# Kernel tuning notes

Hardware: AMD Instinct MI355X
Metric: run time of the kernel (lower is better)

Reference implementation:

```python
import math
import jax
import jax.numpy as jnp
from jax import lax
import numpy as np

D_MODEL = 1024
BATCH = 32
SEQ = 2048
DEPTH = 2

CTX_LEN = 256
GRID_W = 64

GLA_HEADS = 6
GLA_DK = 32
GLA_DV = 64
GLA_GATE_RANK = 16
GLA_TAU = 16.0
GLA_CHUNK = 64
NAT_HEADS = 4
NAT_DH = 64
NAT_WIN_R = 8
NAT_WIN_C = 16
RW_HEADS = 6
RW_DH = 64
RW_DECAY_RANK = 64
RW_A_RANK = 64
RW_GATE_RANK = 128
RW_GN_EPS = 64e-5
RW_DECAY_SCALE = math.exp(-0.5)

ROPE_BASE = 10000.0
LN_EPS = 1e-5

GLA_QK = GLA_HEADS * GLA_DK
GLA_V = GLA_HEADS * GLA_DV
NAT_W = NAT_HEADS * NAT_DH
RW_W = RW_HEADS * RW_DH
MIX_WIDTH = GLA_V + NAT_W + RW_W
FFN_HIDDEN = ((8 * D_MODEL + 3 * 256 - 1) // (3 * 256)) * 256

GLA_SIZES = (GLA_QK, GLA_QK, GLA_V, GLA_V, 2 * GLA_GATE_RANK)
NAT_SIZES = (NAT_W, NAT_W, NAT_W)
RW_SIZES = (RW_W, RW_W, RW_W, 2 * RW_DECAY_RANK, 2 * RW_A_RANK, RW_GATE_RANK)
GLA_COLS = 2 * GLA_QK + 2 * GLA_V + 2 * GLA_GATE_RANK
NAT_COLS = 3 * NAT_W
RW_COLS = 3 * RW_W + 2 * RW_DECAY_RANK + 2 * RW_A_RANK + RW_GATE_RANK
IN_COLS = GLA_COLS + NAT_COLS + RW_COLS


def split_cols(t, sizes):
    return jnp.split(t, [int(s) for s in np.cumsum(sizes)[:-1]], axis=-1)


def layer_norm(x, w, b):
    xf = x.astype(jnp.float32)
    mu = jnp.mean(xf, axis=-1, keepdims=True)
    var = jnp.mean(jnp.square(xf - mu), axis=-1, keepdims=True)
    return (xf - mu) * lax.rsqrt(var + LN_EPS) * w.astype(jnp.float32) + b.astype(jnp.float32)


def rms_norm(x, w):
    xf = x.astype(jnp.float32)
    return xf * lax.rsqrt(jnp.mean(jnp.square(xf), axis=-1, keepdims=True) + LN_EPS) * w.astype(jnp.float32)


def group_norm_heads(x, w, b):
    xf = x.astype(jnp.float32)
    mu = jnp.mean(xf, axis=-1, keepdims=True)
    var = jnp.mean(jnp.square(xf - mu), axis=-1, keepdims=True)
    y = (xf - mu) * lax.rsqrt(var + RW_GN_EPS)
    return y * w.reshape(RW_HEADS, RW_DH).astype(jnp.float32) + b.reshape(RW_HEADS, RW_DH).astype(jnp.float32)


def ada_modulation(cvec, w_mod, b_mod):
    m = jax.nn.silu(cvec) @ w_mod + b_mod
    return jnp.split(m, 6, axis=-1)


def axial_rope_tables(n_tok, dim):
    t = jnp.arange(n_tok, dtype=jnp.int32)
    row = (t // GRID_W).astype(jnp.float32)
    col = (t % GRID_W).astype(jnp.float32)
    n_freq = dim // 4
    inv = ROPE_BASE ** (-jnp.arange(n_freq, dtype=jnp.float32) / n_freq)
    ang = jnp.concatenate([row[:, None] * inv, col[:, None] * inv], axis=-1)
    return jnp.cos(ang), jnp.sin(ang)


def apply_rope(x, cos, sin):
    xf = x.astype(jnp.float32)
    x1, x2 = xf[..., 0::2], xf[..., 1::2]
    c, s = cos[:, None, :], sin[:, None, :]
    return jnp.stack([x1 * c - x2 * s, x1 * s + x2 * c], axis=-1).reshape(x.shape)


def gla_chunked(q, k, v, logd, s0, with_out=True):
    B, H, L, DK = q.shape
    DV = v.shape[-1]
    C = GLA_CHUNK
    N = L // C
    q, k, v = (t.astype(jnp.float32).reshape(B, H, N, C, t.shape[-1]) for t in (q, k, v))
    b = jnp.cumsum(logd.astype(jnp.float32).reshape(B, H, N, C, DK), axis=3)
    b_last = b[:, :, :, -1]
    chunk_kv = jnp.einsum('bhnck,bhncv->bhnkv', k * jnp.exp(b_last[:, :, :, None] - b), v)

    def step(S, inp):
        dec, kv = inp
        return dec[..., None] * S + kv, S

    s_final, s_start = lax.scan(step, s0, (jnp.moveaxis(jnp.exp(b_last), 2, 0), jnp.moveaxis(chunk_kv, 2, 0)))
    if not with_out:
        return None, s_final
    q_e = q * jnp.exp(b)
    k_e = k * jnp.exp(-b)
    lower = jnp.tril(jnp.ones((C, C), dtype=bool))
    att = jnp.where(lower, jnp.einsum('bhnik,bhnjk->bhnij', q_e, k_e), 0.0)
    o = (jnp.einsum('bhnij,bhnjv->bhniv', att, v)
         + jnp.einsum('bhnik,bhnkv->bhniv', q_e, jnp.moveaxis(s_start, 0, 2)))
    return o.reshape(B, H, L, DV), s_final


def gla_two_way(q, k, v, logd2, s0f, s0b, with_out=True):
    of, sf = gla_chunked(q, k, v, logd2[0], s0f, with_out)
    rev = lambda t: jnp.flip(t, axis=2)
    ob, sb = gla_chunked(rev(q), rev(k), rev(v), rev(logd2[1]), s0b, with_out)
    o = of + rev(ob) if with_out else None
    return o, sf, sb


def gla_group(parts_l, parts_c, gate_up, gate_b, norm_w, rope, ctx_out):
    def prep(parts, rope_tab):
        q, k, v, g, dn = parts
        B, L, _ = q.shape
        q = q.reshape(B, L, GLA_HEADS, GLA_DK)
        k = k.reshape(B, L, GLA_HEADS, GLA_DK)
        if rope_tab is not None:
            q = apply_rope(q, *rope_tab)
            k = apply_rope(k, *rope_tab)
        z = jnp.einsum('blgr,grk->gblk', dn.reshape(B, L, 2, GLA_GATE_RANK), gate_up) + gate_b[:, None, None, :]
        logd = jax.nn.log_sigmoid(z.astype(jnp.float32)) / GLA_TAU
        logd = logd.reshape(2, B, L, GLA_HEADS, GLA_DK).transpose(0, 1, 3, 2, 4)
        bhld = lambda t: jnp.swapaxes(t, 1, 2)
        return (bhld(q) * GLA_DK ** -0.5, bhld(k), bhld(v.reshape(B, L, GLA_HEADS, GLA_DV)), logd, g)

    def readout(o, g):
        o = jnp.swapaxes(o, 1, 2)
        B, L = o.shape[:2]
        gate = jax.nn.silu(g.reshape(B, L, GLA_HEADS, GLA_DV).astype(jnp.float32))
        return (rms_norm(o, norm_w) * gate).reshape(B, L, GLA_V)

    qc, kc, vc, dc, gc = prep(parts_c, None)
    s0 = jnp.zeros((qc.shape[0], GLA_HEADS, GLA_DK, GLA_DV), jnp.float32)
    oc, sf, sb = gla_two_way(qc, kc, vc, dc, s0, s0, ctx_out)
    ql, kl, vl, dl, gl = prep(parts_l, rope)
    ol, _, _ = gla_two_way(ql, kl, vl, dl, sf, sb)
    return readout(ol, gl), (readout(oc, gc) if ctx_out else None)


def nat_group(parts_l, parts_c, rpb, ctx_out):
    ql, kl, vl = (t.reshape(t.shape[0], t.shape[1], NAT_HEADS, NAT_DH) for t in parts_l)
    qc, kc, vc = (t.reshape(t.shape[0], t.shape[1], NAT_HEADS, NAT_DH) for t in parts_c)
    B, L = ql.shape[:2]
    R = L // GRID_W
    KR = min(NAT_WIN_R, R)
    KC = NAT_WIN_C
    scale = NAT_DH ** -0.5
    r_idx = jnp.arange(R)
    rows = jnp.clip(r_idx - KR // 2, 0, R - KR)[:, None] + jnp.arange(KR)[None, :]
    cq = jnp.arange(GRID_W)
    col0 = jnp.clip(cq - KC // 2, 0, GRID_W - KC)
    in_win = (cq[None, :] >= col0[:, None]) & (cq[None, :] < col0[:, None] + KC)
    dr = rows - r_idx[:, None] + NAT_WIN_R - 1
    dc = jnp.clip(cq[None, :] - cq[:, None], -(KC - 1), KC - 1) + KC - 1
    bias = rpb[:, dr][:, :, :, dc].transpose(0, 1, 3, 2, 4)

    qg = ql.reshape(B, R, GRID_W, NAT_HEADS, NAT_DH)
    kg = kl.reshape(B, R, GRID_W, NAT_HEADS, NAT_DH)[:, rows]
    vg = vl.reshape(B, R, GRID_W, NAT_HEADS, NAT_DH)[:, rows]
    s_loc = jnp.einsum('brqhd,brkwhd->bhrqkw', qg, kg).astype(jnp.float32) * scale + bias
    s_loc = jnp.where(in_win[:, None, :], s_loc, -jnp.inf)
    s_ctx = jnp.einsum('brqhd,bchd->bhrqc', qg, kc).astype(jnp.float32) * scale
    n_loc = KR * GRID_W
    s = jnp.concatenate([s_loc.reshape(B, NAT_HEADS, R, GRID_W, n_loc), s_ctx], axis=-1)
    p = jax.nn.softmax(s, axis=-1)
    p_loc = p[..., :n_loc].reshape(B, NAT_HEADS, R, GRID_W, KR, GRID_W)
    o = (jnp.einsum('bhrqkw,brkwhd->brqhd', p_loc, vg.astype(jnp.float32))
         + jnp.einsum('bhrqc,bchd->brqhd', p[..., n_loc:], vc.astype(jnp.float32)))
    out_l = o.reshape(B, L, NAT_W)
    if not ctx_out:
        return out_l, None
    sc = jnp.einsum('bihd,bjhd->bhij', qc, kc).astype(jnp.float32) * scale
    oc = jnp.einsum('bhij,bjhd->bihd', jax.nn.softmax(sc, axis=-1), vc.astype(jnp.float32))
    return out_l, oc.reshape(B, qc.shape[1], NAT_W)


def centred_shift(y, mu):
    pad = jnp.pad(y, ((0, 0), (1, 1), (0, 0)))
    return y + (0.5 * (pad[:, :-2] + pad[:, 2:]) - y) * mu


def rwkv7_scan(r, w, k, v, kk, a, s0):
    def step(S, inp):
        r_t, w_t, k_t, v_t, kk_t, a_t = inp
        sa = jnp.einsum('bhvk,bhk->bhv', S, -kk_t)
        S = (S * w_t[:, :, None, :] + sa[..., None] * (kk_t * a_t)[:, :, None, :]
             + v_t[..., None] * k_t[:, :, None, :])
        return S, jnp.einsum('bhvk,bhk->bhv', S, r_t)

    s_final, o = lax.scan(step, s0, tuple(jnp.moveaxis(t, 1, 0) for t in (r, w, k, v, kk, a)))
    return jnp.moveaxis(o, 0, 1), s_final


def rwkv_group(P_l, P_c, mu, w0, wd2, a0, wa2, wg2, k_k, k_a, r_k, gn_w, gn_b, ctx_out):
    def heads(t):
        return t.reshape(t.shape[:-1] + (RW_HEADS, RW_DH)).astype(jnp.float32)

    def prep(P):
        y = centred_shift(P, mu)
        r, k, v, dd, ad, gd = split_cols(y, RW_SIZES)
        B, L, _ = r.shape
        d = w0[:, None, None] + jnp.einsum('blgr,grc->gblc', jnp.tanh(dd.reshape(B, L, 2, RW_DECAY_RANK)), wd2)
        w = jnp.exp(-RW_DECAY_SCALE * jax.nn.sigmoid(d.astype(jnp.float32)))
        a = jax.nn.sigmoid((a0[:, None, None] + jnp.einsum('blgr,grc->gblc', ad.reshape(B, L, 2, RW_A_RANK), wa2)).astype(jnp.float32))
        g = jax.nn.sigmoid(gd) @ wg2
        kk = heads(k * k_k)
        kk = kk * lax.rsqrt(jnp.sum(kk * kk, axis=-1, keepdims=True) + 1e-12)
        kmod = k[None].astype(jnp.float32) * (1.0 + (a - 1.0) * k_a)
        return heads(r), heads(w), heads(kmod), heads(v), kk, heads(a), g

    def two_way(st, s0f, s0b):
        r, w, k, v, kk, a, _ = st
        of, sf = rwkv7_scan(r, w[0], k[0], v, kk, a[0], s0f)
        rev = lambda t: jnp.flip(t, axis=1)
        ob, sb = rwkv7_scan(rev(r), rev(w[1]), rev(k[1]), rev(v), rev(kk), rev(a[1]), s0b)
        return of + rev(ob), sf, sb

    def readout(o, st):
        r, _, k, v, _, _, g = st
        B, L = o.shape[:2]
# ... rest of the reference not shown
```

## Files before the change

kernel.hip:

```cpp
#include <hip/hip_runtime.h>
#include <hip/hip_cooperative_groups.h>
#include <cstdio>
#include <cstdint>
namespace cg = cooperative_groups;
namespace pg8 {
#define PG8_LAS __attribute__((address_space(3)))
typedef unsigned short bf16_t;
typedef short bf16x8 __attribute__((ext_vector_type(8)));
typedef float f32x4 __attribute__((ext_vector_type(4)));
typedef unsigned u32x4 __attribute__((ext_vector_type(4)));
constexpr int BM = 256, BK = 64, HALF = 128, HTB = HALF * BK * 2  , STAGE_BYTES = 8 * HTB, NXCD = 8, WGM = 8;

__host__ __device__ __forceinline__ int lds_byte(int r, int c) { const int st = (r >> 4) * 2 + (c >> 5), rr = r & 15, cc = c & 31, ob = rr * 64 + cc * 2; return st * 1024 + (ob ^ (((ob >> 9) & 1) << 5)); }
__host__ __device__ __forceinline__ void stage_rc(int b, int& R, int& C) { const int st = b / 1024, sb = b % 1024, swz = sb ^ (((sb >> 9) & 1) << 5); R = (st >> 1) * 16 + swz / 64; C = (st & 1) * 32 + (swz % 64) / 2; }
__host__ __device__ __forceinline__ int perm32(int rho) { const int n = rho >> 4, i = rho & 15; return 8 * (i >> 2) + 4 * n + (i & 3); }

struct Unit { int pm, pn; };
struct Gemm { const bf16_t* A; const bf16_t* Bt; int M, N, K; };

struct StaticOrder {
    int nM, nN, nwg, G, c;
    __host__ __device__ void init(int M, int N, int G_, int c_) { nM = M / BM; nN = N / BM; nwg = nM * nN; G = G_; c = c_; }
    __host__ __device__ bool next(int i, Unit& u) const {
        const long L = (long)i * G + c; if (L >= nwg) return false;
// ... 97 lines not shown
struct EpiAny {
    static constexpr bool PERM = true, AFTER_DRAIN = false;
    int mode; EpiStoreBf16 e0; EpiLora e1; EpiRes e2; EpiSwiglu e3;
    __device__ __forceinline__ void operator()(const f32x4 (&acc)[2][2][4][2], const Unit& u, int wr, int wc, int fr, int fq) const {
        if (mode == 0) e0(acc, u, wr, wc, fr, fq); else if (mode == 1) e1(acc, u, wr, wc, fr, fq); else if (mode == 2) e2(acc, u, wr, wc, fr, fq); else e3(acc, u, wr, wc, fr, fq);
    }
};
template <class Epi, class Sched, bool ALIGN_EPI = false, bool SP2 = false>
__device__ __forceinline__ void gemm_phase(PG8_LAS unsigned char* lds, const Gemm g, const Sched& S, const Epi& E, const int tid) {
    const int wid = __builtin_amdgcn_readfirstlane(tid >> 6), lane = tid & 63, wr = wid >> 2, wc = wid & 3, fr = lane & 15, fq = lane >> 4;
    const int K = g.K, nt = K / BK;
    unsigned voffA[2], voffB[2];
#pragma unroll
    for (int i = 0; i < 2; ++i) { int R, C; stage_rc(tid * 16 + i * 8192, R, C); const int Rb = Epi::PERM ? ((R & ~31) + perm32(R & 31)) : R;
        voffA[i] = (unsigned)(R * K + C) * 2u; voffB[i] = (unsigned)(Rb * K + C) * 2u; }
    const size_t kstep = (size_t)(BK * 2);
    const size_t hstep = (size_t)HALF * K * 2;
    const size_t tstep = 2 * hstep;
    const unsigned ldsw = (unsigned)wid * 1024u;
    const int aoff = lds_byte(wr * 64 + fr, fq * 8), boff = lds_byte(wc * 32 + fr, fq * 8);
#define PG8_SA(b, h) (((b) * 2 + (h)) * HTB)
#define PG8_SB(b, h) ((4 + (b) * 2 + (h)) * HTB)
#define PG8_STAGE(bufoff, gbase, voff) do { _Pragma("unroll") for (int _i = 0; _i < 2; ++_i) \
        __builtin_amdgcn_global_load_lds((const unsigned*)((const char*)(gbase) + (voff)[_i]), (PG8_LAS unsigned*)(lds + (bufoff) + ldsw + _i * 8192), 16, 0, 0); } while (0)
#define PG8_LDA(dst, b, h) do { _Pragma("unroll") for (int m = 0; m < 4; ++m) _Pragma("unroll") for (int k = 0; k < 2; ++k) dst[m][k] = *(const PG8_LAS bf16x8*)(lds + PG8_SA(b, h) + aoff + m * 2048 + k * 1024); } while (0)
#define PG8_LDB(dst, b, h) do { _Pragma("unroll") for (int n = 0; n < 2; ++n) _Pragma("unroll") for (int k = 0; k < 2; ++k) dst[n][k] = *(const PG8_LAS bf16x8*)(lds + PG8_SB(b, h) + boff + n * 2048 + k * 1024); } while (0)
#define PG8_MMA(ai, bj, At, Bt) do { __builtin_amdgcn_s_setprio(1); _Pragma("unroll") for (int m = 0; m < 4; ++m) _Pragma("unroll") for (int n = 0; n < 2; ++n) _Pragma("unroll") for (int k = 0; k < 2; ++k) \
        acc[ai][bj][m][n] = __builtin_amdgcn_mfma_f32_16x16x32_bf16(Bt[n][k], At[m][k], acc[ai][bj][m][n], 0, 0, 0); __builtin_amdgcn_s_setprio(0); } while (0)
#define PG8_WAIT_V(n) asm volatile("s_waitcnt vmcnt(" #n ")" ::: "memory")
#define PG8_WAIT_L(n) asm volatile("s_waitcnt lgkmcnt(" #n ")" ::: "memory")
#define PG8_BAR __builtin_amdgcn_s_barrier()
#define PG8_SCHED __builtin_amdgcn_sched_barrier(0)
    Unit cur, nxt; int ui = 0;
    if (!S.next(0, cur)) return;
    f32x4 acc[2][2][4][2];
#pragma unroll
    for (int a = 0; a < 2; ++a)
#pragma unroll
        for (int b = 0; b < 2; ++b)
#pragma unroll
            for (int m = 0; m < 4; ++m)
#pragma unroll
                for (int n = 0; n < 2; ++n) acc[a][b][m][n] = (f32x4){0.f, 0.f, 0.f, 0.f};
    bf16x8 At[4][2], B0[2][2], B1[2][2];
    const char* cA = (const char*)g.A + (size_t)cur.pm * tstep; const char* cB = (const char*)g.Bt + (size_t)cur.pn * tstep;
    S.a_ready(cur);
    if constexpr (SP2) {
        PG8_STAGE(PG8_SB(0, 0), cB, voffB); PG8_STAGE(PG8_SB(0, 1), cB + hstep, voffB); PG8_STAGE(PG8_SA(0, 0), cA, voffA); PG8_STAGE(PG8_SA(0, 1), cA + hstep, voffA);
        if (wr == 1) PG8_BAR;
        PG8_WAIT_V(2); PG8_BAR;
        PG8_STAGE(PG8_SB(1, 0), cB + kstep, voffB); PG8_STAGE(PG8_SA(1, 0), cA + kstep, voffA); PG8_STAGE(PG8_SB(1, 1), cB + hstep + kstep, voffB);
        PG8_WAIT_V(6); PG8_BAR;
    } else {
        PG8_STAGE(PG8_SB(0, 0), cB, voffB); PG8_STAGE(PG8_SA(0, 0), cA, voffA); PG8_STAGE(PG8_SB(0, 1), cB + hstep, voffB); PG8_STAGE(PG8_SA(0, 1), cA + hstep, voffA);
        if (wr == 1) PG8_BAR;
        PG8_WAIT_V(4); PG8_BAR;
        PG8_STAGE(PG8_SB(1, 0), cB + kstep, voffB); PG8_STAGE(PG8_SA(1, 0), cA + kstep, voffA); PG8_STAGE(PG8_SB(1, 1), cB + hstep + kstep, voffB);
        PG8_WAIT_V(6); PG8_BAR;
    }
    for (;;) {
        const bool has_next = S.next(ui + 1, nxt);
        const char* nA = has_next ? (const char*)g.A + (size_t)nxt.pm * tstep : cA; const char* nB = has_next ? (const char*)g.Bt + (size_t)nxt.pn * tstep : cB;
        for (int t = 0; t < nt; t += 2) {
            const bool last = (t == nt - 2);
            const char* a1 = cA + (size_t)(t + 1) * kstep;
            const char* a2 = last ? nA : cA + (size_t)(t + 2) * kstep; const char* b2 = last ? nB : cB + (size_t)(t + 2) * kstep;
            const char* a3 = a2 + kstep; const char* b3 = b2 + kstep;
            if (last && has_next) S.a_ready(nxt);
            if constexpr (SP2) {
            PG8_LDB(B0, 0, 0); PG8_LDB(B1, 0, 1); PG8_SCHED; PG8_LDA(At, 0, 0); PG8_STAGE(PG8_SA(1, 1), a1 + hstep, voffA);
            PG8_WAIT_V(8); PG8_WAIT_L(0); PG8_BAR; PG8_MMA(0, 0, At, B0); PG8_MMA(0, 1, At, B1); PG8_BAR; PG8_SCHED;
            PG8_LDA(At, 0, 1); PG8_STAGE(PG8_SB(0, 0), b2, voffB); PG8_STAGE(PG8_SB(0, 1), b2 + hstep, voffB); PG8_STAGE(PG8_SA(0, 0), a2, voffA);
            PG8_WAIT_V(8); PG8_WAIT_L(0); PG8_BAR; PG8_MMA(1, 0, At, B0); PG8_MMA(1, 1, At, B1); PG8_BAR; PG8_SCHED;
            PG8_LDB(B0, 1, 0); PG8_LDB(B1, 1, 1); PG8_SCHED; PG8_LDA(At, 1, 0); PG8_STAGE(PG8_SA(0, 1), a2 + hstep, voffA);
            PG8_WAIT_V(8); PG8_WAIT_L(0); PG8_BAR; PG8_MMA(0, 0, At, B0); PG8_MMA(0, 1, At, B1); PG8_BAR; PG8_SCHED;
            PG8_LDA(At, 1, 1); PG8_STAGE(PG8_SB(1, 0), b3, voffB); PG8_STAGE(PG8_SB(1, 1), b3 + hstep, voffB); PG8_STAGE(PG8_SA(1, 0), a3, voffA);
            PG8_WAIT_V(8); PG8_WAIT_L(0); PG8_BAR; PG8_MMA(1, 0, At, B0); PG8_MMA(1, 1, At, B1); PG8_BAR; PG8_SCHED;
            } else {
            PG8_LDB(B0, 0, 0); PG8_SCHED; PG8_LDA(At, 0, 0); PG8_STAGE(PG8_SA(1, 1), a1 + hstep, voffA);
            PG8_WAIT_L(8); PG8_BAR; PG8_WAIT_L(0); PG8_MMA(0, 0, At, B0); PG8_BAR; PG8_SCHED;
            PG8_LDB(B1, 0, 1); PG8_STAGE(PG8_SB(0, 0), b2, voffB);
            PG8_BAR; PG8_WAIT_L(0); PG8_MMA(0, 1, At, B1); PG8_BAR;
            PG8_LDA(At, 0, 1); PG8_STAGE(PG8_SA(0, 0), a2, voffA);
            PG8_BAR; PG8_WAIT_L(0); PG8_MMA(1, 0, At, B0); PG8_BAR; PG8_SCHED;
            PG8_STAGE(PG8_SB(0, 1), b2 + hstep, voffB);
            PG8_WAIT_V(6); PG8_BAR; PG8_MMA(1, 1, At, B1); PG8_BAR;
            PG8_LDB(B0, 1, 0); PG8_SCHED; PG8_LDA(At, 1, 0); PG8_STAGE(PG8_SA(0, 1), a2 + hstep, voffA);
            PG8_WAIT_L(8); PG8_BAR; PG8_WAIT_L(0); PG8_MMA(0, 0, At, B0); PG8_BAR; PG8_SCHED;
            PG8_LDB(B1, 1, 1); PG8_STAGE(PG8_SB(1, 0), b3, voffB);
            PG8_BAR; PG8_WAIT_L(0); PG8_MMA(0, 1, At, B1); PG8_BAR;
            PG8_LDA(At, 1, 1); PG8_STAGE(PG8_SA(1, 0), a3, voffA);
            PG8_BAR; PG8_WAIT_L(0); PG8_MMA(1, 0, At, B0); PG8_BAR; PG8_SCHED;
            PG8_STAGE(PG8_SB(1, 1), b3 + hstep, voffB);
            PG8_WAIT_V(6); PG8_BAR; PG8_MMA(1, 1, At, B1); PG8_BAR;
            }
        }
        if constexpr (ALIGN_EPI) { if (wr == 0) PG8_BAR; }
        if constexpr (!Epi::AFTER_DRAIN) { E(acc, cur, wr, wc, fr, fq); S.done(cur); }
        if (!has_next) break;
#pragma unroll
        for (int a = 0; a < 2; ++a)
#pragma unroll
            for (int b = 0; b < 2; ++b)
#pragma unroll
                for (int m = 0; m < 4; ++m)
#pragma unroll
                    for (int n = 0; n < 2; ++n) acc[a][b][m][n] = (f32x4){0.f, 0.f, 0.f, 0.f};
        cur = nxt; cA = nA; cB = nB; ++ui;
        if constexpr (ALIGN_EPI) { if (wr == 1) PG8_BAR; }
    }
    PG8_WAIT_V(0);
    if constexpr (!ALIGN_EPI) { if (wr == 0) PG8_BAR; }
    PG8_BAR;
    if constexpr (Epi::AFTER_DRAIN) { E.fused(acc, cur, wr, wc, fr, fq, lds, wid, lane); S.done(cur); }
#undef PG8_SA
#undef PG8_SB
#undef PG8_STAGE
#undef PG8_LDA
#undef PG8_LDB
#undef PG8_MMA
#undef PG8_WAIT_V
#undef PG8_WAIT_L
#undef PG8_BAR
#undef PG8_SCHED
}
}

#define DI __device__ __forceinline__
#define LAS __attribute__((address_space(3)))
using pg8::bf16_t; using pg8::bf16x8; using pg8::f32x4; using pg8::u32x4; using pg8::cvtpk; using pg8::sigm;
typedef float f32x2 __attribute__((ext_vector_type(2)));
typedef unsigned u32x2 __attribute__((ext_vector_type(2)));

#ifndef NAT_GLA_PCT
#define NAT_GLA_PCT 0
#endif
#ifndef MIXMASK
#define MIXMASK 3
#endif
#ifndef ROLEMASK
#define ROLEMASK 15
#endif
#ifndef PHMASK
#define PHMASK 0xffff
#endif
constexpr int NTHR = 512, NWAVE = 8, LDS_BYTES = 147456;
constexpr int D = 1024, NB = 32, SL = 2048, CL = 256, ML = NB * SL, MC = NB * CL, MT = ML + MC;
constexpr int INC = 3488, PLD = 3584, FH = 2816, LOLD = 1920;
constexpr int C_GQ = 0, C_GK = 192, C_GV = 384, C_GG = 768, C_GDN = 1152;
constexpr int C_NQ = 1184, C_NK = 1440, C_NV = 1696;
constexpr int C_RW = 1952;
constexpr size_t OFF_WIN = 0, OFF_WOUT = 7340032, OFF_W13 = 9437184, OFF_W2 = 20971520, OFF_BT2 = 26738688, WLB = 28311552;
constexpr size_t WS_MOD = 2 * WLB, WS_ROPE = WS_MOD + 1622016, WS_BON = WS_ROPE + 262144, WS_VT = WS_BON + 3538944, WS_AY = WS_VT + 37748736,
                 WS_PB = WS_AY + 150994944, WS_LO = WS_PB + 528482304, WS_END = WS_LO + 283115520;

struct Params { const float* in[29]; float* out; unsigned char* ws; };
enum { I_X = 0, I_C, I_CTX, I_CCTX, I_WMOD, I_BMOD, I_WIN, I_GUP, I_GB, I_GNW, I_RPB, I_MU, I_W0, I_WD2, I_A0, I_WA2, I_WG2, I_KK, I_KA, I_RK, I_GNWT, I_GNB,
       I_WOUT, I_LN1W, I_LN1B, I_W13, I_W2, I_LN2W, I_LN2B };

DI const float* pin(const Params& p, int i) { asm volatile("" : "+s"(i)); return p.in[i]; }
DI float bf2f(bf16_t h) { return __uint_as_float(((unsigned)h) << 16); }
DI float bflo(unsigned u) { return __uint_as_float(u << 16); }
DI float bfhi(unsigned u) { return __uint_as_float(u & 0xffff0000u); }
DI bf16_t f2bf(float f) { return (bf16_t)(cvtpk(f, 0.f) & 0xffffu); }
DI float shx(float v, int m, int lane) { return __int_as_float(__builtin_amdgcn_ds_bpermute((lane ^ m) << 2, __float_as_int(v))); }
#define DPPF(v, ctrl) __int_as_float(__builtin_amdgcn_mov_dpp(__float_as_int(v), (ctrl), 0xf, 0xf, true))
DI float sum4(float v) { v += DPPF(v, 0xB1); v += DPPF(v, 0x4E); return v; }
DI float sum8(float v) { v = sum4(v); v += DPPF(v, 0x141); return v; }
DI float sum16(float v) { v = sum8(v); v += DPPF(v, 0x140); return v; }
DI float x16_sum(float x) { const auto r = __builtin_amdgcn_permlane16_swap(__float_as_uint(x), __float_as_uint(x), false, false); return __uint_as_float(r[0]) + __uint_as_float(r[1]); }
DI float x32_sum(float x) { const auto r = __builtin_amdgcn_permlane32_swap(__float_as_uint(x), __float_as_uint(x), false, false); return __uint_as_float(r[0]) + __uint_as_float(r[1]); }
DI float x16_max(float x) { const auto r = __builtin_amdgcn_permlane16_swap(__float_as_uint(x), __float_as_uint(x), false, false); return fmaxf(__uint_as_float(r[0]), __uint_as_float(r[1])); }
DI float x32_max(float x) { const auto r = __builtin_amdgcn_permlane32_swap(__float_as_uint(x), __float_as_uint(x), false, false); return fmaxf(__uint_as_float(r[0]), __uint_as_float(r[1])); }
DI float wave_sum(float v, int) { return x32_sum(x16_sum(sum16(v))); }
DI void cvt8(const u32x4 u, float* o) { o[0] = bflo(u.x); o[1] = bfhi(u.x); o[2] = bflo(u.y); o[3] = bfhi(u.y); o[4] = bflo(u.z); o[5] = bfhi(u.z); o[6] = bflo(u.w); o[7] = bfhi(u.w); }
DI void load8(const bf16_t* p, float* o) { const u32x4 u = *(const u32x4*)p; o[0] = bflo(u.x); o[1] = bfhi(u.x); o[2] = bflo(u.y); o[3] = bfhi(u.y); o[4] = bflo(u.z); o[5] = bfhi(u.z); o[6] = bflo(u.w); o[7] = bfhi(u.w); }
DI void load16(const bf16_t* p, float (&o)[16]) { load8(p, &o[0]); load8(p + 8, &o[8]); }
DI void shift16(const bf16_t* prow, bool hasm, bool hasp, const float* mu, float (&y)[16]) {
    float c0[16], cm[16], cp[16];
    load16(prow, c0);
    if (hasm) load16(prow - PLD, cm); else {
#pragma unroll
        for (int j = 0; j < 16; ++j) cm[j] = 0.f; }
    if (hasp) load16(prow + PLD, cp); else {
#pragma unroll
        for (int j = 0; j < 16; ++j) cp[j] = 0.f; }
#pragma unroll
    for (int j = 0; j < 16; ++j) y[j] = c0[j] + (0.5f * (cm[j] + cp[j]) - c0[j]) * mu[j];
}
DI void step_row(int s, int g, int b, int& row, int& ts, int& Ls) {
    if (s < CL) { ts = g ? (CL - 1 - s) : s; row = ML + b * CL + ts; Ls = CL; }
    else { const int u = s - CL; ts = g ? (SL - 1 - u) : u; row = b * SL + ts; Ls = SL; }
}

DI void transpose_item(const float* W, int N, bf16_t* WT, int Kd, size_t dst_row0, int k0, int n0, LAS float* scr, int lane) {
#pragma unroll 8
    for (int i = 0; i < 32; ++i) { const int kk = 2 * i + (lane >> 5); scr[kk * 33 + (lane & 31)] = W[(size_t)(k0 + kk) * N + n0 + (lane & 31)]; }
    asm volatile("s_waitcnt lgkmcnt(0)" ::: "memory");
    const int c = lane & 7;
#pragma unroll
    for (int j = 0; j < 4; ++j) { const int n = (lane >> 3) + 8 * j; const LAS float* s = scr + (8 * c) * 33 + n;
        u32x4 o; o.x = cvtpk(s[0 * 33], s[1 * 33]); o.y = cvtpk(s[2 * 33], s[3 * 33]); o.z = cvtpk(s[4 * 33], s[5 * 33]); o.w = cvtpk(s[6 * 33], s[7 * 33]);
        *(u32x4*)(WT + (dst_row0 + n) * Kd + k0 + 8 * c) = o; }
    asm volatile("s_waitcnt lgkmcnt(0)" ::: "memory");
}

DI void phase_prologue(const Params& p, LAS unsigned char* lds, int tid, int lane, int wave) {
    unsigned char* ws = p.ws;
    float* MOD = (float*)(ws + WS_MOD);
    {
        LAS float* sc = (LAS float*)lds;
        LAS float* part = (LAS float*)(lds + 135168);
        for (int i = tid; i < 33 * 1024; i += NTHR) { const int bi = i >> 10, k = i & 1023; const float cv = bi < 32 ? pin(p, I_C)[bi * 1024 + k] : pin(p, I_CCTX)[k]; sc[k * 33 + bi] = cv * sigm(cv); }
        __syncthreads();
        for (int u = blockIdx.x; u < 192; u += gridDim.x) {
            const int l = u / 96, n0 = (u % 96) * 64;
            float acc[33];
#pragma unroll
            for (int bi = 0; bi < 33; ++bi) acc[bi] = 0.f;
            const float* wp = pin(p, I_WMOD) + (size_t)l * 1024 * 6144 + n0 + lane;
#pragma unroll 4
            for (int kk = 0; kk < 128; ++kk) { const int k = wave * 128 + kk; const float w = wp[(size_t)k * 6144];
#pragma unroll
                for (int bi = 0; bi < 33; ++bi) acc[bi] += sc[k * 33 + bi] * w; }
            for (int w = 0; w < NWAVE; ++w) {
                if (wave == w) {
#pragma unroll
                    for (int bi = 0; bi < 33; ++bi) { if (w == 0) part[bi * 64 + lane] = acc[bi]; else part[bi * 64 + lane] += acc[bi]; } }
                __syncthreads();
            }
            for (int i = tid; i < 33 * 64; i += NTHR) { const int bi = i >> 6, n = i & 63; MOD[(size_t)(l * 33 + bi) * 6144 + n0 + n] = part[i] + pin(p, I_BMOD)[l * 6144 + n0 + n]; }
            __syncthreads();
        }
        __syncthreads();
    }
    const int gw = blockIdx.x * NWAVE + wave, NGW = gridDim.x * NWAVE;
    const int gt = blockIdx.x * NTHR + tid, NGT = gridDim.x * NTHR;
    {
        LAS float* scr = (LAS float*)(lds + wave * 8448);
        constexpr int IT_IN = 16 * 109, IT_OUT = 16 * 32, IT_13 = 16 * 176, IT_2 = 44 * 32, IT_L = IT_IN + IT_OUT + IT_13 + IT_2;
        for (int it = gw; it < 2 * IT_L; it += NGW) {
            const int l = it / IT_L; int r = it % IT_L;
            unsigned char* wl = ws + (size_t)l * WLB;
            if (r < IT_IN) { const int kb = r / 109, nb = r % 109;
                transpose_item(pin(p, I_WIN) + (size_t)l * 1024 * INC, INC, (bf16_t*)(wl + OFF_WIN), 1024, (size_t)nb * 32, kb * 64, nb * 32, scr, lane); continue; }
            r -= IT_IN;
            if (r < IT_OUT) { const int kb = r / 32, nb = r % 32;
                transpose_item(pin(p, I_WOUT) + (size_t)l * 1024 * 1024, 1024, (bf16_t*)(wl + OFF_WOUT), 1024, (size_t)nb * 32, kb * 64, nb * 32, scr, lane); continue; }
            r -= IT_OUT;
            if (r < IT_13) { const int kb = r / 176, nb = r % 176; const int n0 = nb * 32;
                const int j = n0 < FH ? n0 : n0 - FH; const size_t drow = (size_t)(256 * (j / 128) + (n0 < FH ? 0 : 128) + (j % 128));
                transpose_item(pin(p, I_W13) + (size_t)l * 1024 * 2 * FH, 2 * FH, (bf16_t*)(wl + OFF_W13), 1024, drow, kb * 64, n0, scr, lane); continue; }
            r -= IT_13;
            { const int kb = r / 32, nb = r % 32;
                transpose_item(pin(p, I_W2) + (size_t)l * FH * 1024, 1024, (bf16_t*)(wl + OFF_W2), FH, (size_t)nb * 32, kb * 64, nb * 32, scr, lane); }
        }
    }
    for (int i = gt; i < 2 * 96 * 1024; i += NGT) { const int l = i / (96 * 1024), r = i % (96 * 1024); ((bf16_t*)(ws + (size_t)l * WLB + OFF_WIN))[(size_t)INC * 1024 + r] = 0; }
    for (int i = gt; i < 2 * 2048 * 384; i += NGT) {
        const int l = i / (2048 * 384), r = i % (2048 * 384), n = r / 384, k = r % 384;
        float v = 0.f;
        if (n < 1536) { const int g = n / 768, h = (n % 768) / 128, which = (n % 128) / 64, ch = n % 64, c = h * 64 + ch;
            const int kb = which ? 128 + 64 * g : 64 * g;
            if (k >= kb && k < kb + 64) v = (which ? pin(p, I_WA2) : pin(p, I_WD2))[((size_t)(l * 2 + g) * 64 + (k - kb)) * 384 + c]; }
        else if (n < 1920) { if (k >= 256) v = pin(p, I_WG2)[((size_t)l * 128 + (k - 256)) * 384 + (n - 1536)]; }
        ((bf16_t*)(ws + (size_t)l * WLB + OFF_BT2))[r] = f2bf(v);
    }
    for (int i = gt; i < SL * 16; i += NGT) { const int t = i >> 4, pi = i & 15; const float pos = (float)(pi < 8 ? (t >> 6) : (t & 63));
        const float inv = powf(10000.0f, -(float)(pi & 7) * 0.125f); const float ang = pos * inv;
        float* rt = (float*)(ws + WS_ROPE) + (size_t)i * 2; rt[0] = cosf(ang); rt[1] = sinf(ang); }
}

DI void phase_modulate0(const Params& p, int lane, int wave) {
    const int gw = blockIdx.x * NWAVE + wave, NGW = gridDim.x * NWAVE;
    const float* MOD = (const float*)(p.ws + WS_MOD); bf16_t* A = (bf16_t*)(p.ws + WS_AY);
    for (int row = gw; row < MT; row += NGW) {
        const float* src = row < ML ? pin(p, I_X) + (size_t)row * D : pin(p, I_CTX) + (size_t)(row - ML) * D;
        const int bi = row < ML ? (row >> 11) : 32; const float* md = MOD + (size_t)bi * 6144;
#pragma unroll
        for (int j = 0; j < 4; ++j) { const int c = 4 * (lane + 64 * j); const f32x4 v = *(const f32x4*)(src + c), sh = *(const f32x4*)(md + c), sc = *(const f32x4*)(md + 1024 + c);
            u32x2 o; o.x = cvtpk(v[0] * (1.f + sc[0]) + sh[0], v[1] * (1.f + sc[1]) + sh[1]); o.y = cvtpk(v[2] * (1.f + sc[2]) + sh[2], v[3] * (1.f + sc[3]) + sh[3]);
            *(u32x2*)(A + (size_t)row * D + c) = o; }
    }
}
DI void phase_ln(const Params& p, int lane, int wave, int nrows, const float* lnw, const float* lnb, const float* modl, int sh_ofs, int sc_ofs, bool write_x, bool write_A) {
    const int gw = blockIdx.x * NWAVE + wave, NGW = gridDim.x * NWAVE;
    bf16_t* A = (bf16_t*)(p.ws + WS_AY); float* tc = (float*)(p.ws + WS_VT);
    f32x4 nx[4];
    if (gw < nrows) { const float* t0 = gw < ML ? p.out + (size_t)gw * D : tc + (size_t)(gw - ML) * D;
#pragma unroll
        for (int j = 0; j < 4; ++j) nx[j] = *(const f32x4*)(t0 + 4 * (lane + 64 * j)); }
    for (int row = gw; row < nrows; row += NGW) {
        const bool lat = row < ML;
        float* t = lat ? p.out + (size_t)row * D : tc + (size_t)(row - ML) * D;
        const int bi = lat ? (row >> 11) : 32;
        f32x4 v[4]; float s = 0.f;
#pragma unroll
        for (int j = 0; j < 4; ++j) { v[j] = nx[j]; s += (v[j][0] + v[j][1]) + (v[j][2] + v[j][3]); }
        { const int rn = row + NGW; if (rn < nrows) { const float* tn = rn < ML ? p.out + (size_t)rn * D : tc + (size_t)(rn - ML) * D;
#pragma unroll
            for (int j = 0; j < 4; ++j) nx[j] = *(const f32x4*)(tn + 4 * (lane + 64 * j)); } }
        const float mean = wave_sum(s, lane) * (1.f / D); float s2 = 0.f;
#pragma unroll
        for (int j = 0; j < 4; ++j) { v[j] = v[j] - mean; s2 += (v[j][0] * v[j][0] + v[j][1] * v[j][1]) + (v[j][2] * v[j][2] + v[j][3] * v[j][3]); }
        const float rstd = rsqrtf(wave_sum(s2, lane) * (1.f / D) + 1e-5f);
        const float* md = modl + (size_t)bi * 6144;
#pragma unroll
// ... 291 lines not shown
    float vv = buf[96 + lane];
    for (int st = 0; st < 16; ++st) {
        const LAS f32x4* W = (const LAS f32x4*)(buf + st * GL_STEP);
        const LAS float* bn = buf + (st < 15 ? st + 1 : st) * GL_STEP;
        const LAS f32x4* Wn = (const LAS f32x4*)bn;
        const f32x2 vv2 = (f32x2){vv, vv};
        f32x2 oacc[4];
#pragma unroll
        for (int i = 0; i < 4; ++i) oacc[i] = (f32x2){0.f, 0.f};
#pragma unroll
        for (int gi = 0; gi < 2; ++gi) {
            const int cu = gi, nx = gi ^ 1;
#pragma unroll
            for (int j = 0; j < 4; ++j) { const LAS f32x4* Wx = gi == 0 ? W : Wn; const int i = gi == 0 ? 4 + j : j;
                U[nx][3 * j] = Wx[i]; U[nx][3 * j + 1] = Wx[8 + i]; U[nx][3 * j + 2] = Wx[16 + i]; }
            if (gi == 1) vv = bn[96 + lane];
#pragma unroll
            for (int j = 0; j < 4; ++j) { const int i = 4 * gi + j; const f32x4 a4 = U[cu][3 * j], k4 = U[cu][3 * j + 1], q4 = U[cu][3 * j + 2];
                S[2 * i] = S[2 * i] * (f32x2){a4[0], a4[1]} + vv2 * (f32x2){k4[0], k4[1]}; S[2 * i + 1] = S[2 * i + 1] * (f32x2){a4[2], a4[3]} + vv2 * (f32x2){k4[2], k4[3]};
                oacc[(2 * i) & 3] += S[2 * i] * (f32x2){q4[0], q4[1]}; oacc[(2 * i + 1) & 3] += S[2 * i + 1] * (f32x2){q4[2], q4[3]}; }
            asm volatile("" : "+v"(oacc[0]), "+v"(oacc[1]), "+v"(oacc[2]), "+v"(oacc[3]) :: "memory");
        }
        const f32x2 o2 = (oacc[0] + oacc[1]) + (oacc[2] + oacc[3]);
        int row, ts, Ls; step_row(16 * c + st, g, b, row, ts, Ls);
        { const float ov = o2[0] + o2[1]; if (!dry || ov == 1.2345e37f) AY[(size_t)row * D + g * 384 + h * 64 + lane] = f2bf(ov); }
    }
}
DI void scan_unit_rw(const Params& p, int l, int su, LAS unsigned char* lds, int tid, int lane, int wave, bool dry) {
    LAS float* RWB = (LAS float*)lds; LAS float* CSB = (LAS float*)(lds + 143616);
    __syncthreads();
    for (int i = tid; i < 2 * 384; i += NTHR) { const int sl = i / 384, r = i % 384, a = r >> 6, ch = r & 63; const int it = 2 * su + sl, hh = (it >> 1) % 6;
        float v;
        if (a < 3) v = pin(p, I_MU)[(size_t)l * 1536 + a * 384 + hh * 64 + ch];
        else v = (a == 3 ? pin(p, I_KK) : (a == 4 ? pin(p, I_KA) : pin(p, I_RK)))[(size_t)l * 384 + hh * 64 + ch];
        CSB[i] = v; }
    __syncthreads();
    if (wave < 4) {
        asm volatile("" : "+v"(lane));
        const int slot = wave >> 1, hf = wave & 1, item = 2 * su + slot;
        f32x2 S[16];
#pragma unroll
        for (int i = 0; i < 16; ++i) S[i] = (f32x2){0.f, 0.f};
        __syncthreads();
        for (int c = 0; c < NCHUNK; ++c) { rwkv_scan_chunk(p, item, c, RWB + (slot * 2 + (c & 1)) * RW_BUF, S, lane, hf, dry); __syncthreads(); }
    } else if (wave < 6) {
        asm volatile("" : "+v"(lane));
        const int slot = wave & 1, item = 2 * su + slot;
        RwRaw R; rwkv_load(p, item, 0, R, lane);
        rwkv_compute(p, item, 0, R, RWB + (slot * 2 + 0) * RW_BUF, CSB + slot * 384, lane);
        rwkv_load(p, item, 1, R, lane);
        __syncthreads();
        for (int c = 0; c < NCHUNK; ++c) {
            if (c + 1 < NCHUNK) { rwkv_compute(p, item, c + 1, R, RWB + (slot * 2 + ((c + 1) & 1)) * RW_BUF, CSB + slot * 384, lane); if (c + 2 < NCHUNK) rwkv_load(p, item, c + 2, R, lane); }
            __syncthreads(); }
    } else {
        __syncthreads();
        for (int c = 0; c < NCHUNK; ++c) __syncthreads();
    }
}
DI void scan_unit_gl(const Params& p, int l, int gu, LAS unsigned char* lds, int tid, int lane, int wave, bool dry) {
    LAS float* GLB = (LAS float*)lds; LAS float* GUB = (LAS float*)(lds + 122880);
    __syncthreads();
    for (int i = tid; i < 6 * 544; i += NTHR) { const int sl = i / 544, r = i % 544; const int it = 6 * gu + sl, gg = it & 1, hh = (it >> 1) % 6;
        GUB[i] = r < 512 ? pin(p, I_GUP)[((size_t)(l * 2 + gg) * 16 + (r >> 5)) * 192 + hh * 32 + (r & 31)] : pin(p, I_GB)[(size_t)(l * 2 + gg) * 192 + hh * 32 + (r - 512)]; }
    __syncthreads();
    if (wave < 6) {
        asm volatile("" : "+v"(lane));
        const int item = 6 * gu + wave;
        f32x2 Sg[16];
#pragma unroll
        for (int i = 0; i < 16; ++i) Sg[i] = (f32x2){0.f, 0.f};
        __syncthreads();
        for (int c = 0; c < NCHUNK; ++c) { gla_scan_chunk(p, item, c, GLB + (wave * 2 + (c & 1)) * GL_BUF, Sg, lane, dry); __syncthreads(); }
    } else {
        asm volatile("" : "+v"(lane));
        const int s0 = (wave - 6) * 3;
        GlRaw R0, R1, R2;
        gla_load(p, 6 * gu + s0, 0, R0, lane); gla_load(p, 6 * gu + s0 + 1, 0, R1, lane); gla_load(p, 6 * gu + s0 + 2, 0, R2, lane);
        gla_compute(p, 6 * gu + s0, 0, R0, GLB + ((s0) * 2) * GL_BUF, GUB + (s0) * 544, lane);
        gla_compute(p, 6 * gu + s0 + 1, 0, R1, GLB + ((s0 + 1) * 2) * GL_BUF, GUB + (s0 + 1) * 544, lane);
        gla_compute(p, 6 * gu + s0 + 2, 0, R2, GLB + ((s0 + 2) * 2) * GL_BUF, GUB + (s0 + 2) * 544, lane);
        gla_load(p, 6 * gu + s0, 1, R0, lane); gla_load(p, 6 * gu + s0 + 1, 1, R1, lane); gla_load(p, 6 * gu + s0 + 2, 1, R2, lane);
        __syncthreads();
        for (int c = 0; c < NCHUNK; ++c) {
            if (c + 1 < NCHUNK) { const int nb = (c + 1) & 1;
                gla_compute(p, 6 * gu + s0, c + 1, R0, GLB + ((s0) * 2 + nb) * GL_BUF, GUB + (s0) * 544, lane);
                gla_compute(p, 6 * gu + s0 + 1, c + 1, R1, GLB + ((s0 + 1) * 2 + nb) * GL_BUF, GUB + (s0 + 1) * 544, lane);
                gla_compute(p, 6 * gu + s0 + 2, c + 1, R2, GLB + ((s0 + 2) * 2 + nb) * GL_BUF, GUB + (s0 + 2) * 544, lane);
                if (c + 2 < NCHUNK) { gla_load(p, 6 * gu + s0, c + 2, R0, lane); gla_load(p, 6 * gu + s0 + 1, c + 2, R1, lane); gla_load(p, 6 * gu + s0 + 2, c + 2, R2, lane); } }
            __syncthreads(); }
    }
}
DI void phase_mixers(const Params& p, int l, LAS unsigned char* lds, int tid, int lane, int wave, bool dry = false, int which = 3) {
    const int G = gridDim.x, bx = blockIdx.x;
    if (which & 1) for (int u = bx; u < 256; u += G) { if (u < 192) scan_unit_rw(p, l, u, lds, tid, lane, wave, dry); else scan_unit_gl(p, l, u - 192, lds, tid, lane, wave, dry); }
    const int nnat = NB * 4 * 32 * 4, nnatc = l == 0 ? NB * 4 * 16 : 0;
    if (which & 2) {
        const int ntot = nnat + nnatc;
        int n1 = 0;
        if (G == 256 && NAT_GLA_PCT > 0) {
            n1 = (ntot * NAT_GLA_PCT / 100) & ~7;
            if (bx >= 192) for (int id = (bx - 192) * NWAVE + wave; id < n1; id += 64 * NWAVE) { if (id < nnat) nat_unit(p, l, id, false, lane); else nat_unit(p, l, id - nnat, true, lane); }
        }
        int nwv = G * NWAVE, w0v = bx * NWAVE + wave;
        if (G == 256 && NAT_GLA_PCT < 0) { nwv = 192 * NWAVE; if (bx >= 192) w0v = ntot; }
        for (int id = n1 + w0v; id < ntot; id += nwv) { if (id < nnat) nat_unit(p, l, id, false, lane); else nat_unit(p, l, id - nnat, true, lane); }
    }
}

DI void phase_readout(const Params& p, int l, int nrows, int lane, int wave) {
    const int gw = blockIdx.x * NWAVE + wave, NGW = gridDim.x * NWAVE;
    const bf16_t* PB = (const bf16_t*)(p.ws + WS_PB); bf16_t* AY = (bf16_t*)(p.ws + WS_AY);
    const float* LOf = (const float*)(p.ws + WS_LO); const bf16_t* LOb = (const bf16_t*)(p.ws + WS_LO); const float* BON = (const float*)(p.ws + WS_BON);
    const bool act = lane < 48; const int c8 = act ? 8 * lane : 0, h = c8 >> 6;
    float nw[8], gnw[8], gnb[8], mu[8];
    { const float* a = pin(p, I_GNW) + l * 64 + (c8 & 63); const float* b = pin(p, I_GNWT) + l * 384 + c8; const float* c = pin(p, I_GNB) + l * 384 + c8; const float* d = pin(p, I_MU) + (size_t)l * 1536 + 768 + c8;
#pragma unroll
      for (int j = 0; j < 8; ++j) { nw[j] = a[j]; gnw[j] = b[j]; gnb[j] = c[j]; mu[j] = d[j]; } }
    for (int row = gw; row < nrows; row += NGW) {
        const bool lat = row < ML; const int t = lat ? (row & (SL - 1)) : ((row - ML) & (CL - 1)); const int Ls = lat ? SL : CL;
        const bf16_t* pr = PB + (size_t)row * PLD; bf16_t* yr = AY + (size_t)row * D;
        const u32x4 r_of = *(const u32x4*)(yr + c8), r_ob = *(const u32x4*)(yr + 384 + c8), r_gg = *(const u32x4*)(pr + C_GG + c8);
        const u32x4 r_nat = *(const u32x4*)(yr + 768 + 8 * (lane & 31));
        const float* lf = LOf + (size_t)row * (LOLD / 2) + c8;
        const f32x4 f0 = *(const f32x4*)lf, f1 = *(const f32x4*)(lf + 4), b0 = *(const f32x4*)(lf + 384), b1 = *(const f32x4*)(lf + 388);
        const bf16_t* pv = pr + C_RW + 768 + c8;
        const u32x4 r_v0 = *(const u32x4*)pv, r_vm = *(const u32x4*)(t > 0 ? pv - PLD : pv), r_vp = *(const u32x4*)(t < Ls - 1 ? pv + PLD : pv);
        const u32x4 r_gt = *(const u32x4*)(LOb + (size_t)row * LOLD + 1536 + c8);
        const float bon = BON[(size_t)row * 12 + h] + BON[(size_t)row * 12 + 6 + h];
        const float mm = t > 0 ? 0.5f : 0.f, mp = t < Ls - 1 ? 0.5f : 0.f;
        float of[8], ob[8], gg[8], v0[8], vm[8], vp[8], gt[8];
        cvt8(r_of, of); cvt8(r_ob, ob); cvt8(r_gg, gg); cvt8(r_v0, v0); cvt8(r_vm, vm); cvt8(r_vp, vp); cvt8(r_gt, gt);
        float og[8], orw[8]; float ss = 0.f, sm = 0.f;
#pragma unroll
        for (int j = 0; j < 8; ++j) { og[j] = of[j] + ob[j]; ss += og[j] * og[j]; orw[j] = (j < 4 ? f0[j & 3] : f1[j & 3]) + (j < 4 ? b0[j & 3] : b1[j & 3]); sm += orw[j]; }
        ss = sum8(ss); sm = sum8(sm);
        const float mean = sm * (1.f / 64.f); float sq = 0.f;
#pragma unroll
        for (int j = 0; j < 8; ++j) { orw[j] -= mean; sq += orw[j] * orw[j]; }
        sq = sum8(sq);
        float e1 = 1e-5f, e2 = 64e-5f; asm volatile("" : "+v"(e1), "+v"(e2));
        const float rg = rsqrtf(ss * (1.f / 64.f) + e1), rn = rsqrtf(sq * (1.f / 64.f) + e2);
        float yg[8], yw[8];
#pragma unroll
        for (int j = 0; j < 8; ++j) { yg[j] = og[j] * rg * nw[j] * (gg[j] * sigm(gg[j]));
            const float vs = v0[j] + ((mm * vm[j] + mp * vp[j]) - v0[j]) * mu[j];
            yw[j] = (orw[j] * rn * gnw[j] + gnb[j] + bon * vs) * gt[j]; }
        asm volatile("s_waitcnt vmcnt(0)" ::: "memory");
        if (act) { u32x4 o; o.x = cvtpk(yg[0], yg[1]); o.y = cvtpk(yg[2], yg[3]); o.z = cvtpk(yg[4], yg[5]); o.w = cvtpk(yg[6], yg[7]); *(u32x4*)(yr + c8) = o;
            u32x4 w; w.x = cvtpk(yw[0], yw[1]); w.y = cvtpk(yw[2], yw[3]); w.z = cvtpk(yw[4], yw[5]); w.w = cvtpk(yw[6], yw[7]); *(u32x4*)(yr + 640 + c8) = w; }
        if (lane < 32) *(u32x4*)(yr + 384 + 8 * lane) = r_nat;
    }
}

DI void grid_sync_probe() { cg::this_grid().sync(); }
DI void run_step(const Params& p, const int step, LAS unsigned char* lds, int tid, int lane, int wave) {
    const int G = gridDim.x, bx = blockIdx.x;
    unsigned char* ws = p.ws;
    const float* MOD = (const float*)(ws + WS_MOD);
    float* TC = (float*)(ws + WS_VT);
    {
        const int l = step < 2 ? 0 : (step - 2) / 10, st = step < 2 ? -1 : (step - 2) % 10;
        unsigned char* wl = ws + (size_t)l * WLB;
        const float* modl = MOD + (size_t)l * 33 * 6144;
        const int Mff = l == 0 ? MT : ML;
        if (st == 0 || st == 2 || st == 5 || st == 7 || st == 8) {
            const bf16_t* gA = (const bf16_t*)(ws + WS_AY); const bf16_t* gB; int gM = Mff, gN = 1024, gK = 1024, mode = 2;
            bf16_t* eO = (bf16_t*)(ws + WS_PB); const float* ex = (const float*)p.out; const float* exc = (const float*)TC; int gofs = 2 * 1024;
            if (st == 0) { gB = (const bf16_t*)(wl + OFF_WIN); gM = MT; gN = PLD; mode = 0; }
            else if (st == 2) { gB = (const bf16_t*)(wl + OFF_BT2); gM = MT; gN = 2048; gK = 384; mode = 1; eO = (bf16_t*)(ws + WS_LO); }
            else if (st == 5) { gB = (const bf16_t*)(wl + OFF_WOUT); if (l == 0) { ex = pin(p, I_X); exc = pin(p, I_CTX); } }
            else if (st == 7) { gB = (const bf16_t*)(wl + OFF_W13); gN = 2 * FH; mode = 3; }
            else { gA = (const bf16_t*)(ws + WS_PB); gB = (const bf16_t*)(wl + OFF_W2); gK = FH; gofs = 5 * 1024; }
            asm volatile("" : "+s"(gK), "+s"(gM), "+s"(gN), "+s"(mode), "+s"(gofs));
            asm volatile("" : "+s"(gA), "+s"(gB), "+s"(eO), "+s"(ex), "+s"(exc));
            const pg8::Gemm g{gA, gB, gM, gN, gK};
            const pg8::EpiAny E{mode, pg8::EpiStoreBf16{eO, PLD}, pg8::EpiLora{eO, pin(p, I_W0) + (size_t)l * 768, pin(p, I_A0) + (size_t)l * 768},
                                pg8::EpiRes{ex, exc, p.out, TC, modl, gofs}, pg8::EpiSwiglu{eO}};
            pg8::StaticOrder S; S.init(g.M, g.N, G, bx);
#if defined(PROBE_GEMM)
            int nrep = (st == 0 || st == 2 || st == 7) ? 2 : 1; asm volatile("" : "+s"(nrep));
#pragma unroll 1
            for (int rep = 0; rep < nrep; ++rep) { pg8::gemm_phase<pg8::EpiAny, pg8::StaticOrder, true, true>(lds, g, S, E, tid); __syncthreads(); }
#else
            pg8::gemm_phase<pg8::EpiAny, pg8::StaticOrder, true, true>(lds, g, S, E, tid);
#endif
        }
#ifndef ONLYGEMM
        else if (step == 0) phase_prologue(p, lds, tid, lane, wave);
        else if (step == 1) phase_modulate0(p, lane, wave);
        else if (st == 1) phase_prep(p, l, lds, lane, wave);
#if defined(PROBE_MIX)
        else if (st == 3) { int nrep = 2; asm volatile("" : "+s"(nrep));
#pragma unroll 1
            for (int rep = 0; rep < nrep; ++rep) { phase_mixers(p, l, lds, tid, lane, wave, rep + 1 < nrep, rep + 1 < nrep ? PROBE_MIX : 3); __syncthreads(); grid_sync_probe(); } }
#else
        else if (st == 3) phase_mixers(p, l, lds, tid, lane, wave);
#endif
        else if (st == 4) phase_readout(p, l, Mff, lane, wave);
        else if (st == 6) phase_ln(p, lane, wave, Mff, pin(p, I_LN1W) + l * 1024, pin(p, I_LN1B) + l * 1024, modl, 3 * 1024, 4 * 1024, true, true);
        else {
            if (l == 0) phase_ln(p, lane, wave, MT, pin(p, I_LN2W), pin(p, I_LN2B), MOD + (size_t)33 * 6144, 0, 1024, true, true);
            else phase_ln(p, lane, wave, ML, pin(p, I_LN2W) + 1024, pin(p, I_LN2B) + 1024, modl, 0, 1024, true, false);
        }
#endif
    }
}
#ifdef MULTI_LAUNCH
template <int STEP> __global__ void __launch_bounds__(NTHR, 2) k_step(Params p) {
    extern __shared__ __attribute__((aligned(16))) unsigned char smem[];
    const int tid = threadIdx.x, lane = tid & 63, wave = __builtin_amdgcn_readfirstlane(tid >> 6);
    run_step(p, STEP, (LAS unsigned char*)smem, tid, lane, wave);
}
template <int STEP> static void launch_steps(const Params& p, int grid, hipStream_t stream) {
    static bool attr_done = false;
    if (!attr_done) { (void)hipFuncSetAttribute((const void*)k_step<STEP>, hipFuncAttributeMaxDynamicSharedMemorySize, LDS_BYTES); attr_done = true; }
    hipLaunchKernelGGL(k_step<STEP>, dim3(grid), dim3(NTHR), LDS_BYTES, stream, p);
    if constexpr (STEP + 1 < 22) launch_steps<STEP + 1>(p, grid, stream);
}
#else
__global__ void __launch_bounds__(NTHR, 2) hybrid_fwd(Params p) {
    extern __shared__ __attribute__((aligned(16))) unsigned char smem[];
    LAS unsigned char* lds = (LAS unsigned char*)smem;
    cg::grid_group grid = cg::this_grid();
    const int wave0 = __builtin_amdgcn_readfirstlane((int)threadIdx.x >> 6);
#if defined(PROBE_REPEAT)
    bool repeated = false;
#endif
#pragma unroll 1
    for (int step = 0; step < 22; ++step) {
        unsigned msk = ~0u; int wave_ = wave0;
        asm volatile("" : "+s"(msk), "+s"(wave_));
        const int lane_ = (int)__builtin_amdgcn_mbcnt_hi(msk, __builtin_amdgcn_mbcnt_lo(msk, 0u));
        const int tid_ = wave_ * 64 + lane_;
        run_step(p, step, lds, tid_, lane_, wave_);
        if (step != 21) grid.sync();
#if defined(PROBE_REPEAT)
        { const int st_ = step < 2 ? -1 : (step - 2) % 10; const bool rep_ok = ((PROBE_REPEAT & 1) && (st_ == 0 || st_ == 2 || st_ == 7)) || ((PROBE_REPEAT & 2) && st_ == 1) || ((PROBE_REPEAT & 4) && step == 0) || ((PROBE_REPEAT & 8) && step == 1);
          if (rep_ok && !repeated) { repeated = true; --step; } else repeated = false; }
#endif
    }
}
#endif

extern "C" void kernel_launch(void* const* d_in, const int* in_sizes, int n_in, void* d_out, int out_size, void* d_ws, size_t ws_size, hipStream_t stream) {
    static int grid = 0;
    if (grid == 0) {
        int dev = 0, cus = 0, per_cu = 0;
        if (n_in != 29 || ws_size < WS_END) { fprintf(stderr, "kernel_launch: unexpected n_in %d / ws_size %zu (need %zu)\n", n_in, ws_size, (size_t)WS_END); }
        hipGetDevice(&dev);
        hipDeviceGetAttribute(&cus, hipDeviceAttributeMultiprocessorCount, dev);
#ifndef MULTI_LAUNCH
        if (hipFuncSetAttribute((const void*)hybrid_fwd, hipFuncAttributeMaxDynamicSharedMemorySize, LDS_BYTES) != hipSuccess) fprintf(stderr, "kernel_launch: hipFuncSetAttribute failed\n");
        if (hipOccupancyMaxActiveBlocksPerMultiprocessor(&per_cu, (const void*)hybrid_fwd, NTHR, LDS_BYTES) != hipSuccess || per_cu < 1) { fprintf(stderr, "kernel_launch: occupancy query gave %d\n", per_cu); per_cu = 1; }
#endif
        (void)hipGetLastError();
        grid = cus > 0 ? cus : 256;
    }
    Params p{};
    for (int i = 0; i < 29; ++i) p.in[i] = (const float*)d_in[i];
    p.out = (float*)d_out; p.ws = (unsigned char*)d_ws;
#ifdef MULTI_LAUNCH
    launch_steps<0>(p, grid, stream);
#else
    void* args[] = {&p};
    hipError_t e = hipLaunchCooperativeKernel((const void*)hybrid_fwd, dim3(grid), dim3(NTHR), args, LDS_BYTES, stream);
    if (e != hipSuccess) fprintf(stderr, "kernel_launch: cooperative launch failed: %s (grid %d)\n", hipGetErrorString(e), grid);
#endif
}
```

Before: 9.519 ms.

## Replace cooperative grid sync with hierarchical per-XCD atomic barrier

Swaps the cooperative-groups grid.sync between persistent-kernel steps for a custom two-level barrier. Blocks first arrive on a per-XCD counter, and one representative per XCD then arrives on a global counter, which cuts cross-die atomic contention on each of the many step boundaries. It adds a workspace region that is memset before every launch, timeout and escape logic on the spin loops, and LDS state for the per-XCD counts. The risk is subtle memory-ordering bugs, since correctness depends on the release/acquire fences placed around the relaxed atomics.

```diff
diff --git a/kernel.hip b/kernel.hip
--- a/kernel.hip
+++ b/kernel.hip
@@ -273,7 +273,7 @@
 constexpr int C_RW = 1952;
 constexpr size_t OFF_WIN = 0, OFF_WOUT = 7340032, OFF_W13 = 9437184, OFF_W2 = 20971520, OFF_BT2 = 26738688, WLB = 28311552;
 constexpr size_t WS_MOD = 2 * WLB, WS_ROPE = WS_MOD + 1622016, WS_BON = WS_ROPE + 262144, WS_VT = WS_BON + 3538944, WS_AY = WS_VT + 37748736,
-                 WS_PB = WS_AY + 150994944, WS_LO = WS_PB + 528482304, WS_END = WS_LO + 283115520;
+                 WS_PB = WS_AY + 150994944, WS_LO = WS_PB + 528482304, WS_BAR = WS_LO + 283115520, WS_END = WS_BAR + 16384;
 
 struct Params { const float* in[29]; float* out; unsigned char* ws; };
 enum { I_X = 0, I_C, I_CTX, I_CCTX, I_WMOD, I_BMOD, I_WIN, I_GUP, I_GB, I_GNW, I_RPB, I_MU, I_W0, I_WD2, I_A0, I_WA2, I_WG2, I_KK, I_KA, I_RK, I_GNWT, I_GNB,
@@ -871,6 +871,75 @@
         if (lane < 32) *(u32x4*)(yr + 384 + 8 * lane) = r_nat;
     }
 }
+
+#define XB_TMO      128
+#define XB_XCNT(j)  (256  + 64 * (j))
+#define XB_XSUB(j)  (1280 + 64 * (j))
+#define XB_XGEN(j)  (2304 + 64 * (j))
+#define XB_TOP      3328
+#define XB_TOPGEN   3392
+#define XCD_BAR_WORDS 3456
+#define XB_SPIN_CAP (1u << 18)
+
+__device__ __forceinline__ unsigned xb_ld(unsigned* p)              { return __hip_atomic_load(p, __ATOMIC_RELAXED, __HIP_MEMORY_SCOPE_AGENT); }
+__device__ __forceinline__ unsigned xb_add(unsigned* p, unsigned v) { return __hip_atomic_fetch_add(p, v, __ATOMIC_RELAXED, __HIP_MEMORY_SCOPE_AGENT); }
+__device__ __forceinline__ unsigned xb_xcc_id() { return (unsigned)__builtin_amdgcn_s_getreg((3 << 11) | 20) & 0xFu; }
+#define XB_SPIN(cond, bar) do { unsigned _sp = 0; while (cond) { __builtin_amdgcn_s_sleep(1); \
+    if ((++_sp & 255u) == 0u) { if (xb_ld(&(bar)[XB_TMO])) break; if (_sp > XB_SPIN_CAP) { atomicAdd(&(bar)[XB_TMO], 1u); break; } } } } while (0)
+
+struct XcdBarrier {
+    unsigned* bar; unsigned x;
+    volatile LAS unsigned* st;
+};
+
+__device__ __forceinline__ XcdBarrier xcd_barrier_post(unsigned* bar, volatile LAS unsigned* st, int tid) {
+    XcdBarrier b; b.bar = bar; b.x = xb_xcc_id(); b.st = st;
+    if (tid == 0) (void)xb_add(&bar[XB_XCNT(b.x)], 1u);
+    return b;
+}
+__device__ __forceinline__ void xcd_barrier_complete(unsigned* bar, unsigned x, unsigned& nloc, unsigned& nx) {
+    const unsigned G = gridDim.x * gridDim.y * gridDim.z;
+    unsigned sum, cnt, mine, sp = 0u;
+    for (;;) {
+        sum = 0u; cnt = 0u; mine = 0u;
+#pragma unroll
+        for (unsigned j = 0; j < 16; ++j) { const unsigned c = xb_ld(&bar[XB_XCNT(j)]); sum += c; cnt += (c > 0u) ? 1u : 0u; mine = (j == x) ? c : mine; }
+        if (sum == G) break;
+        __builtin_amdgcn_s_sleep(1);
+        if ((++sp & 255u) == 0u) { if (xb_ld(&bar[XB_TMO])) break; if (sp > XB_SPIN_CAP) { atomicAdd(&bar[XB_TMO], 1u); break; } }
+    }
+    nloc = mine > 0u ? mine : 1u; nx = cnt > 0u ? cnt : 1u;
+}
+
+__device__ __forceinline__ void xcd_barrier(const XcdBarrier& b, int tid) {
+    asm volatile("s_waitcnt vmcnt(0)" ::: "memory");
+    __syncthreads();
+    if (tid == 0) {
+        unsigned* bar = b.bar;
+        __builtin_amdgcn_s_waitcnt(0);
+        unsigned nloc = b.st[0], nx = b.st[1];
+        if (nloc == 0u) { xcd_barrier_complete(bar, b.x, nloc, nx); b.st[0] = nloc; b.st[1] = nx; }
+        const unsigned old = xb_add(&bar[XB_XSUB(b.x)], 1u);
+        const unsigned gen = old / nloc;
+        if (old + 1u == (gen + 1u) * nloc) {
+            __builtin_amdgcn_fence(__ATOMIC_RELEASE, "agent");
+            asm volatile("s_waitcnt vmcnt(0)" ::: "memory");
+            const unsigned og = xb_add(&bar[XB_TOP], 1u);
+            const unsigned tg = og / nx;
+            if (og + 1u == (tg + 1u) * nx) xb_add(&bar[XB_TOPGEN], 1u);
+            else XB_SPIN(xb_ld(&bar[XB_TOPGEN]) == tg, bar);
+            __builtin_amdgcn_fence(__ATOMIC_ACQUIRE, "agent");
+            xb_add(&bar[XB_XGEN(b.x)], 1u);
+            asm volatile("s_waitcnt vmcnt(0)" ::: "memory");
+        } else {
+            XB_SPIN(xb_ld(&bar[XB_XGEN(b.x)]) == gen, bar);
+            __builtin_amdgcn_fence(__ATOMIC_ACQUIRE, "agent");
+            asm volatile("s_waitcnt vmcnt(0)" ::: "memory");
+        }
+    }
+    __syncthreads();
+}
+
 
 DI void grid_sync_probe() { cg::this_grid().sync(); }
 DI void run_step(const Params& p, const int step, LAS unsigned char* lds, int tid, int lane, int wave) {
@@ -943,6 +1012,7 @@
     LAS unsigned char* lds = (LAS unsigned char*)smem;
     cg::grid_group grid = cg::this_grid();
     const int wave0 = __builtin_amdgcn_readfirstlane((int)threadIdx.x >> 6);
+    volatile LAS unsigned* MISC = (volatile LAS unsigned*)(lds + LDS_BYTES - 64);
 #if defined(PROBE_REPEAT)
     bool repeated = false;
 #endif
@@ -952,8 +1022,14 @@
         asm volatile("" : "+s"(msk), "+s"(wave_));
         const int lane_ = (int)__builtin_amdgcn_mbcnt_hi(msk, __builtin_amdgcn_mbcnt_lo(msk, 0u));
         const int tid_ = wave_ * 64 + lane_;
-        run_step(p, step, lds, tid_, lane_, wave_);
-        if (step != 21) grid.sync();
+        const int stepu = __builtin_amdgcn_readfirstlane(step);
+        run_step(p, stepu, lds, tid_, lane_, wave_);
+        XcdBarrier bar; bar.bar = (unsigned*)(p.ws + WS_BAR); bar.x = xb_xcc_id(); bar.st = MISC;
+        if (stepu == 0) {
+            if (tid_ < 2) MISC[tid_] = 0u;
+            if (tid_ == 0) (void)xb_add(&bar.bar[XB_XCNT(bar.x)], 1u);
+            grid.sync();
+        } else if (stepu != 21) xcd_barrier(bar, tid_);
 #if defined(PROBE_REPEAT)
         { const int st_ = step < 2 ? -1 : (step - 2) % 10; const bool rep_ok = ((PROBE_REPEAT & 1) && (st_ == 0 || st_ == 2 || st_ == 7)) || ((PROBE_REPEAT & 2) && st_ == 1) || ((PROBE_REPEAT & 4) && step == 0) || ((PROBE_REPEAT & 8) && step == 1);
           if (rep_ok && !repeated) { repeated = true; --step; } else repeated = false; }
@@ -982,6 +1058,7 @@
 #ifdef MULTI_LAUNCH
     launch_steps<0>(p, grid, stream);
 #else
+    (void)hipMemsetAsync((unsigned char*)d_ws + WS_BAR, 0, 16384, stream);
     void* args[] = {&p};
     hipError_t e = hipLaunchCooperativeKernel((const void*)hybrid_fwd, dim3(grid), dim3(NTHR), args, LDS_BYTES, stream);
     if (e != hipSuccess) fprintf(stderr, "kernel_launch: cooperative launch failed: %s (grid %d)\n", hipGetErrorString(e), grid);
```

After: 9.268 ms. 1.03x faster.
